# Kernel tuning notes

Measured on AMD Instinct MI355X. Metric: run time of the kernel, lower is better.

The kernel has to match this reference:

```python
"""Hybrid bidirectional encoder layer: Hymba-style parallel head groups (short gated convolution + grouped-query attention with QK-norm and 2-D axial rotary) sharing one input and one output projection, followed by a PEER product-key expert-retrieval channel mixer. 16 learned meta tokens are prepended to every sequence and dropped from the output.

Inputs:  x_prompt (BATCH, SEQ, D_MODEL), x_sample (DEC_BATCH, DEC_SEQ, D_MODEL), weights (leading DEPTH axis).
Outputs: (y_prompt (BATCH, SEQ, D_MODEL), y_sample (DEC_BATCH, DEC_SEQ, D_MODEL)).
"""
import jax, jax.numpy as jnp
from jax import lax

D_MODEL = 1024
BATCH = 16
SEQ = 2048
DEPTH = 1
DEC_BATCH = 8
DEC_SEQ = 2048

N_META = 16
GRID_W = 64
CONV_WIDTH = 512
CONV_GROUPS = 8
CONV_KERNEL = 3
N_HEADS = 8
N_KV_HEADS = 2
Q_PER_KV = N_HEADS // N_KV_HEADS
HEAD_DIM = 64
AXIS_DIM = HEAD_DIM // 2
ROPE_THETA = 10000.0
Q_BLOCK = 128
ATTN_WIDTH = N_HEADS * HEAD_DIM
KV_WIDTH = N_KV_HEADS * HEAD_DIM
MIX_WIDTH = CONV_WIDTH + ATTN_WIDTH
IN_WIDTH = 3 * CONV_WIDTH + ATTN_WIDTH + 2 * KV_WIDTH
IN_SPLITS = [CONV_WIDTH, 2 * CONV_WIDTH, 3 * CONV_WIDTH,
             3 * CONV_WIDTH + ATTN_WIDTH, 3 * CONV_WIDTH + ATTN_WIDTH + KV_WIDTH]
PEER_HEADS = 8
PEER_NKEYS = 128
PEER_EXPERTS = PEER_NKEYS * PEER_NKEYS
PEER_QDIM = 256
PEER_HALF = PEER_QDIM // 2
PEER_TOPK = 16
PEER_CHUNK = 256
EPS = 1e-6


def rmsnorm(x, g):
    x32 = x.astype(jnp.float32)
    y = x32 * lax.rsqrt(jnp.mean(x32 * x32, axis=-1, keepdims=True) + EPS)
    return (y * g.astype(jnp.float32)).astype(x.dtype)


def group_rmsnorm(x, g, n_groups):
    shp = x.shape
    x32 = x.astype(jnp.float32).reshape(shp[:-1] + (n_groups, shp[-1] // n_groups))
    y = x32 * lax.rsqrt(jnp.mean(x32 * x32, axis=-1, keepdims=True) + EPS)
    return (y.reshape(shp) * g.astype(jnp.float32)).astype(x.dtype)


def axial_rope_tables(n_tokens):
    rows = n_tokens // GRID_W
    row_ids = jnp.repeat(jnp.arange(rows, dtype=jnp.int32), GRID_W)
    col_ids = jnp.tile(jnp.arange(GRID_W, dtype=jnp.int32), rows)
    meta = jnp.zeros((N_META,), jnp.int32)
    row = jnp.concatenate([meta, row_ids]).astype(jnp.float32)
    col = jnp.concatenate([meta, col_ids]).astype(jnp.float32)
    freqs = ROPE_THETA ** (-jnp.arange(0, AXIS_DIM, 2, dtype=jnp.float32) / AXIS_DIM)
    ang_r = row[:, None] * freqs[None, :]
    ang_c = col[:, None] * freqs[None, :]
    return (jnp.cos(ang_r), jnp.sin(ang_r), jnp.cos(ang_c), jnp.sin(ang_c))


def _rotate(x, cos, sin):
    half = x.shape[-1] // 2
    x1, x2 = x[..., :half], x[..., half:]
    cos = cos[None, :, None, :]
    sin = sin[None, :, None, :]
    return jnp.concatenate([x1 * cos - x2 * sin, x2 * cos + x1 * sin], axis=-1)


def apply_axial_rope(x, tables):
    cos_r, sin_r, cos_c, sin_c = tables
    x32 = x.astype(jnp.float32)
    out = jnp.concatenate([_rotate(x32[..., :AXIS_DIM], cos_r, sin_r),
                           _rotate(x32[..., AXIS_DIM:], cos_c, sin_c)], axis=-1)
    return out.astype(x.dtype)


def attend_block(qb, k, v):
    s = jnp.einsum('bqgrd,bkgd->bgrqk', qb, k, preferred_element_type=jnp.float32) * (HEAD_DIM ** -0.5)
    p = jax.nn.softmax(s, axis=-1).astype(v.dtype)
    return jnp.einsum('bgrqk,bkgd->bqgrd', p, v)


def gqa_attention(q, k, v):
    Bx, L = q.shape[0], q.shape[1]
    n = L - N_META
    out_meta = attend_block(q[:, :N_META], k, v)
    q_real = q[:, N_META:].reshape(Bx, n // Q_BLOCK, Q_BLOCK, N_KV_HEADS, Q_PER_KV, HEAD_DIM)
    q_real = jnp.moveaxis(q_real, 1, 0)
    out_real = lax.map(lambda qb: attend_block(qb, k, v), q_real)
    out_real = jnp.moveaxis(out_real, 0, 1).reshape(Bx, n, N_KV_HEADS, Q_PER_KV, HEAD_DIM)
    return jnp.concatenate([out_meta, out_real], axis=1)


def depthwise_conv3(u, w):
    up = jnp.pad(u, ((0, 0), (1, 1), (0, 0)))
    return up[:, :-2] * w[0] + up[:, 1:-1] * w[1] + up[:, 2:] * w[2]


def peer_ffn(x, wq, subkeys, u_tab, v_tab):
    Bx, L, D = x.shape
    T = Bx * L
    xf = x.reshape(T, D)
    q = (xf @ wq).reshape(T, PEER_HEADS, 2, PEER_HALF)
    s = jnp.einsum('thpc,hpnc->thpn', q, subkeys, preferred_element_type=jnp.float32)
    sv, si = lax.top_k(s, PEER_TOPK)
    cand = (sv[..., 0, :, None] + sv[..., 1, None, :]).reshape(T, PEER_HEADS, PEER_TOPK * PEER_TOPK)
    cand_idx = (si[..., 0, :, None] * PEER_NKEYS + si[..., 1, None, :]).reshape(T, PEER_HEADS, PEER_TOPK * PEER_TOPK)
    cv, cp = lax.top_k(cand, PEER_TOPK)
    eidx = jnp.take_along_axis(cand_idx, cp, axis=-1)
    gates = jax.nn.softmax(cv, axis=-1).astype(x.dtype)
    pad = (-T) % PEER_CHUNK
    nc = (T + pad) // PEER_CHUNK
    xp = jnp.pad(xf, ((0, pad), (0, 0))).reshape(nc, PEER_CHUNK, D)
    ip = jnp.pad(eidx, ((0, pad), (0, 0), (0, 0))).reshape(nc, PEER_CHUNK, PEER_HEADS, PEER_TOPK)
    gp = jnp.pad(gates, ((0, pad), (0, 0), (0, 0))).reshape(nc, PEER_CHUNK, PEER_HEADS, PEER_TOPK)

    def chunk(args):
        xc, ic, gc = args
        uc = jnp.take(u_tab, ic, axis=0)
        a = jax.nn.gelu(jnp.einsum('thkd,td->thk', uc, xc), approximate=False) * gc
        vc = jnp.take(v_tab, ic, axis=0)
        return jnp.einsum('thk,thkd->td', a, vc)

    out = lax.map(chunk, (xp, ip, gp))
    return out.reshape(nc * PEER_CHUNK, D)[:T].reshape(Bx, L, D)


def layer(h, tables, norm_mix_g, w_in, conv_w, q_norm_g, k_norm_g, conv_out_g, attn_out_g,
          w_out, norm_ffn_g, peer_wq, peer_subkeys, peer_u, peer_v):
    Bx, L, _ = h.shape
    xn = rmsnorm(h, norm_mix_g)
    z = xn @ w_in
    gate_b, gate_c, hc, q, k, v = jnp.split(z, IN_SPLITS, axis=-1)
    y_conv = gate_b * depthwise_conv3(gate_c * hc, conv_w)
    y_conv = group_rmsnorm(y_conv, conv_out_g, CONV_GROUPS)
    q = rmsnorm(q.reshape(Bx, L, N_HEADS, HEAD_DIM), q_norm_g)
    k = rmsnorm(k.reshape(Bx, L, N_KV_HEADS, HEAD_DIM), k_norm_g)
    q = apply_axial_rope(q, tables).reshape(Bx, L, N_KV_HEADS, Q_PER_KV, HEAD_DIM)
    k = apply_axial_rope(k, tables)
    v = v.reshape(Bx, L, N_KV_HEADS, HEAD_DIM)
    y_attn = gqa_attention(q, k, v).reshape(Bx, L, ATTN_WIDTH)
    y_attn = group_rmsnorm(y_attn, attn_out_g, N_HEADS)
    h = h + jnp.concatenate([y_conv, y_attn], axis=-1) @ w_out
    h = h + peer_ffn(rmsnorm(h, norm_ffn_g), peer_wq, peer_subkeys, peer_u, peer_v)
    return h


def encode(x, meta_tokens, norm_mix_g, w_in, conv_w, q_norm_g, k_norm_g, conv_out_g, attn_out_g,
           w_out, norm_ffn_g, peer_wq, peer_subkeys, peer_u, peer_v):
    Bx, n, _ = x.shape
    meta = jnp.broadcast_to(meta_tokens.astype(x.dtype)[None], (Bx, N_META, D_MODEL))
    h = jnp.concatenate([meta, x], axis=1)
    tables = axial_rope_tables(n)
    for l in range(DEPTH):
        h = layer(h, tables, norm_mix_g[l], w_in[l], conv_w[l], q_norm_g[l], k_norm_g[l],
                  conv_out_g[l], attn_out_g[l], w_out[l], norm_ffn_g[l], peer_wq[l],
                  peer_subkeys[l], peer_u[l], peer_v[l])
    return h[:, N_META:]


def setup_inputs(seed: int = 0) -> dict:
    key = jax.random.key(seed)
    ks = jax.random.split(key, 16)
    nrm = jax.random.normal
    f32 = jnp.float32
    return {
        'x_prompt': nrm(ks[0], (BATCH, SEQ, D_MODEL), f32),
        'x_sample': nrm(ks[1], (DEC_BATCH, DEC_SEQ, D_MODEL), f32),
        'meta_tokens': nrm(ks[2], (N_META, D_MODEL), f32),
        'norm_mix_g': 1.0 + 0.05 * nrm(ks[3], (DEPTH, D_MODEL), f32),
        'w_in': nrm(ks[4], (DEPTH, D_MODEL, IN_WIDTH), f32) * D_MODEL ** -0.5,
        'conv_w': nrm(ks[5], (DEPTH, CONV_KERNEL, CONV_WIDTH), f32) * CONV_KERNEL ** -0.5,
        'q_norm_g': 1.0 + 0.05 * nrm(ks[6], (DEPTH, HEAD_DIM), f32),
        'k_norm_g': 1.0 + 0.05 * nrm(ks[7], (DEPTH, HEAD_DIM), f32),
        'conv_out_g': 1.0 + 0.05 * nrm(ks[8], (DEPTH, CONV_WIDTH), f32),
        'attn_out_g': 1.0 + 0.05 * nrm(ks[9], (DEPTH, ATTN_WIDTH), f32),
        'w_out': nrm(ks[10], (DEPTH, MIX_WIDTH, D_MODEL), f32) * MIX_WIDTH ** -0.5,
        'norm_ffn_g': 1.0 + 0.05 * nrm(ks[11], (DEPTH, D_MODEL), f32),
        'peer_wq': nrm(ks[12], (DEPTH, D_MODEL, PEER_HEADS * PEER_QDIM), f32) * D_MODEL ** -0.5,
        'peer_subkeys': nrm(ks[13], (DEPTH, PEER_HEADS, 2, PEER_NKEYS, PEER_HALF), f32) * PEER_HALF ** -0.5,
        'peer_u': nrm(ks[14], (DEPTH, PEER_EXPERTS, D_MODEL), f32) * D_MODEL ** -0.5,
        'peer_v': nrm(ks[15], (DEPTH, PEER_EXPERTS, D_MODEL), f32) * 0.25,
    }


def reference(x_prompt, x_sample, meta_tokens, norm_mix_g, w_in, conv_w, q_norm_g, k_norm_g,
              conv_out_g, attn_out_g, w_out, norm_ffn_g, peer_wq, peer_subkeys, peer_u, peer_v):
    y_prompt = encode(x_prompt, meta_tokens, norm_mix_g, w_in, conv_w, q_norm_g, k_norm_g,
                      conv_out_g, attn_out_g, w_out, norm_ffn_g, peer_wq, peer_subkeys, peer_u, peer_v)
    y_sample = encode(x_sample, meta_tokens, norm_mix_g, w_in, conv_w, q_norm_g, k_norm_g,
                      conv_out_g, attn_out_g, w_out, norm_ffn_g, peer_wq, peer_subkeys, peer_u, peer_v)
    return (y_prompt, y_sample)
```

## Files before the change

kernel.hip:

```cpp
#include <hip/hip_runtime.h>
#include <hip/hip_cooperative_groups.h>
#include <cstdint>
#include <cstdio>
namespace cg = cooperative_groups;

#ifndef MK_N_LAUNCHES
#define MK_N_LAUNCHES 1
#endif

typedef unsigned short bf16_t;
typedef short bf16x8 __attribute__((ext_vector_type(8)));
typedef float f32x4 __attribute__((ext_vector_type(4)));
typedef unsigned u32x4 __attribute__((ext_vector_type(4)));
typedef unsigned u32x2 __attribute__((ext_vector_type(2)));
#define LAS __attribute__((address_space(3)))

constexpr int NB = 24, NBP = 16, SEQ = 2048, DM = 1024, NTOK = NB * SEQ;
constexpr int NMETA = 16, INW = 2304, KROWS = 2112;
constexpr int NKEYS = SEQ + NMETA;
constexpr int PQ = 2048;
constexpr float EPS = 1e-6f;
constexpr float C2 = 0.125f * 1.4426950408889634f;
constexpr int NWAVES = 8, NTHR = 512;
constexpr int LDS_BYTES = 163840;
constexpr int NPHASE = 11;

constexpr size_t MiB = 1u << 20;
constexpr size_t WS_CTL = 0;
constexpr size_t WS_WIN = 1 * MiB;
constexpr size_t WS_WOUT = 6 * MiB;
constexpr size_t WS_WQ = 8 * MiB;
constexpr size_t WS_SUBK = 12 * MiB;
constexpr size_t WS_ZMETA = 12 * MiB + 512 * 1024;
constexpr size_t WS_ROPE = WS_ZMETA + 256 * 1024;
constexpr size_t WS_UT = 13 * MiB;
constexpr size_t WS_USC = 29 * MiB, WS_VSC = WS_USC + 64 * 1024;
constexpr size_t WS_SS = WS_USC + 256 * 1024;
constexpr size_t SLICE4 = (size_t)16384 * 128;
constexpr size_t WS_XA = 32 * MiB;
constexpr size_t WS_EI = WS_XA, WS_GT = WS_XA + 12 * MiB;
constexpr size_t WS_Z = 128 * MiB;
constexpr size_t WS_HB = WS_Z;
constexpr size_t WS_QP = WS_Z + 96 * MiB;
constexpr size_t WS_PB = WS_QP;
constexpr size_t WS_AB = WS_PB + (size_t)4 * 49152 * 128 * 4;
constexpr size_t WS_Q = 416 * MiB;
constexpr size_t WS_X8 = WS_Q;
constexpr size_t WS_KB = 464 * MiB;
constexpr size_t WS_VB = 477 * MiB;
constexpr size_t WS_END = 490 * MiB;
constexpr float X8SCALE = 8.0f;
constexpr float WQSCALE = 64.0f;
constexpr float A8SCALE = 256.0f;

struct Args {
    const float* xp; const float* xs; const float* meta; const float* g_mix; const float* w_in; const float* conv_w;
    const float* qg; const float* kg; const float* conv_g; const float* attn_g; const float* w_out; const float* g_ffn;
    const float* wq; const float* subk; const float* pu; const float* pv;
    float* out; unsigned char* ws; int ph_lo, ph_hi;
};

__device__ __forceinline__ unsigned f2bf(float f) { unsigned u = __builtin_bit_cast(unsigned, f); return (u + 0x7fffu + ((u >> 16) & 1u)) >> 16; }
typedef float f32x2_pk __attribute__((ext_vector_type(2))); typedef __bf16 bf16x2_pk __attribute__((ext_vector_type(2)));
__device__ __forceinline__ unsigned pk2(float lo, float hi) { const f32x2_pk v = {lo, hi}; const bf16x2_pk b = __builtin_convertvector(v, bf16x2_pk); return __builtin_bit_cast(unsigned, b); }
__device__ __forceinline__ float bflo(unsigned w) { return __builtin_bit_cast(float, w << 16); }
__device__ __forceinline__ float bfhi(unsigned w) { return __builtin_bit_cast(float, w & 0xffff0000u); }
__device__ __forceinline__ float bf2f(bf16_t h) { return __builtin_bit_cast(float, (unsigned)h << 16); }
__device__ __forceinline__ void unpack8(u32x4 w, float* f) {
    f[0] = bflo(w.x); f[1] = bfhi(w.x); f[2] = bflo(w.y); f[3] = bfhi(w.y); f[4] = bflo(w.z); f[5] = bfhi(w.z); f[6] = bflo(w.w); f[7] = bfhi(w.w);
}
__device__ __forceinline__ u32x4 pack8(const float* f) { u32x4 w; w.x = pk2(f[0], f[1]); w.y = pk2(f[2], f[3]); w.z = pk2(f[4], f[5]); w.w = pk2(f[6], f[7]); return w; }
__device__ __forceinline__ float wave_sum(float v) {
#pragma unroll
    for (int o = 1; o < 64; o <<= 1) v += __shfl_xor(v, o);
    return v;
}
__device__ __forceinline__ float wave_max(float v) {
#pragma unroll
    for (int o = 1; o < 64; o <<= 1) v = fmaxf(v, __shfl_xor(v, o));
    return v;
}
__device__ __forceinline__ const float* xrow_ptr(const Args& a, int r) { return r < NBP * SEQ ? a.xp + (size_t)r * DM : a.xs + (size_t)(r - NBP * SEQ) * DM; }

__device__ __forceinline__ int permin(int n  ) {
    if (n >= 512 && n < 1536) { const int hc = (n - 512) >> 9, c = (n - 512) & 511; return 512 + (c >> 7) * 256 + hc * 128 + (c & 127); }
    if (n >= 1536 && n < 2048) { const int c = n - 1536, hh = c >> 6, half = (c >> 5) & 1; return 1536 + 256 * (hh >> 2) + 128 * half + 32 * (hh & 3) + (c & 31); }
    if (n >= 2048) { const int c = n - 2048, s = c >> 6, half = (c >> 5) & 1; return 2048 + 128 * half + 32 * s + (c & 31); }
    return n; }
__device__ __forceinline__ void p0_transpose_item(const float* W, int K, int N, bf16_t* WT, float* scr, int item, int lane, const float* gk = nullptr  , bool dperm = false) {
    const int nblk = N / 32, kb = item / nblk, nb = item % nblk, k0 = 64 * kb, n0 = 32 * nb, nd0 = dperm ? permin(n0) : n0;
#pragma unroll 8
    for (int i = 0; i < 32; ++i) { const int kk = 2 * i + (lane >> 5); scr[kk * 33 + (lane & 31)] = W[(size_t)(k0 + kk) * N + n0 + (lane & 31)] * (gk ? gk[k0 + kk] : 1.0f); }
    asm volatile("s_waitcnt lgkmcnt(0)" ::: "memory");
    const int c = lane & 7;
#pragma unroll
    for (int j = 0; j < 4; ++j) { const int n = (lane >> 3) + 8 * j; const float* s = scr + (8 * c) * 33 + n;
// ... 55 lines not shown
        if (lane == 0) scale[row] = s;
#pragma unroll
        for (int j = 0; j < 4; ++j) v[j] = vn[j];
    }
}
__device__ __forceinline__ void p0_prologue(const Args& a, unsigned char* lds, int tid, int lane, int wave) {
    const int G = gridDim.x, gw = blockIdx.x * NWAVES + wave, NGW = G * NWAVES;
    float* ldsf = (float*)lds;
    if (blockIdx.x < INW / 64) {
        float* xm = ldsf;
        float* red = ldsf + 16 * 1024;
#pragma unroll
        for (int rr = 0; rr < 2; ++rr) { const int r = 2 * wave + rr; f32x4 v[4]; float ss = 0.f;
#pragma unroll
            for (int j = 0; j < 4; ++j) { v[j] = *(const f32x4*)(a.meta + (size_t)r * DM + (lane + 64 * j) * 4); ss += v[j].x * v[j].x + v[j].y * v[j].y + v[j].z * v[j].z + v[j].w * v[j].w; }
            const float rstd = 1.0f / sqrtf(wave_sum(ss) * (1.0f / DM) + EPS);
#pragma unroll
            for (int j = 0; j < 4; ++j) { const int c = (lane + 64 * j) * 4; const f32x4 g = *(const f32x4*)(a.g_mix + c); *(f32x4*)(xm + r * 1024 + c) = v[j] * rstd * g; }
        }
        __syncthreads();
        const int n0 = blockIdx.x * 64, k0 = wave * 128;
        float acc[16];
#pragma unroll
        for (int r = 0; r < 16; ++r) acc[r] = 0.f;
        for (int kb = k0; kb < k0 + 128; kb += 16) { float wv[16];
#pragma unroll
            for (int q = 0; q < 16; ++q) wv[q] = a.w_in[(size_t)(kb + q) * INW + n0 + lane];
#pragma unroll
            for (int q = 0; q < 16; ++q)
#pragma unroll
                for (int r = 0; r < 16; ++r) acc[r] += xm[r * 1024 + kb + q] * wv[q]; }
#pragma unroll
        for (int r = 0; r < 16; ++r) red[(wave * 16 + r) * 64 + lane] = acc[r];
        __syncthreads();
        float* zmeta = (float*)(a.ws + WS_ZMETA);
        for (int o = tid; o < 1024; o += NTHR) { const int r = o >> 6, c = o & 63; float s = 0.f;
#pragma unroll
            for (int w = 0; w < 8; ++w) s += red[(w * 16 + r) * 64 + c];
            zmeta[r * INW + n0 + c] = s; }
        __syncthreads();
    }
    if (blockIdx.x == INW / 64) {
        float* rope = (float*)(a.ws + WS_ROPE);
        for (int i = tid; i < 64 * 16; i += NTHR) { const int pos = i >> 4, f = i & 15;
            const float freq = exp2f(-(float)f * (13.287712379549449f / 16.0f)); const float rev = (float)pos * freq * 0.15915494309189535f; const float fr = rev - floorf(rev);
            rope[2 * i] = __builtin_amdgcn_cosf(fr); rope[2 * i + 1] = __builtin_amdgcn_sinf(fr); }
    }
    if ((int)blockIdx.x > INW / 64 || G <= INW / 64 + 1) {
        float* scr = ldsf + wave * (64 * 33);
        constexpr int I_IN = (DM / 64) * (INW / 32), I_OUT = (DM / 64) * (DM / 32), I_WQ = (DM / 64) * (PQ / 32);
        const int first = (G <= INW / 64 + 1) ? 0 : INW / 64 + 1, nw = (G - first) * NWAVES;
        for (int it = ((int)blockIdx.x - first) * NWAVES + wave; it < I_IN + I_OUT + I_WQ; it += nw) {
            int r = it;
            if (r < I_IN) { p0_transpose_item(a.w_in, DM, INW, (bf16_t*)(a.ws + WS_WIN), scr, r, lane, nullptr, true); continue; } r -= I_IN;
            if (r < I_OUT) { p0_transpose_item(a.w_out, DM, DM, (bf16_t*)(a.ws + WS_WOUT), scr, r, lane); continue; } r -= I_OUT;
            p0_transpose_item_fp8(a.wq, DM, PQ, a.ws + WS_WQ, scr, r, lane, a.g_ffn, WQSCALE);
        }
    }
    {
        const size_t gtid = (size_t)blockIdx.x * NTHR + tid, nth = (size_t)G * NTHR;
        cast_region(a.subk, (bf16_t*)(a.ws + WS_SUBK), (size_t)16 * 128 * 128, gtid, nth);
        for (size_t i = gtid; i < (size_t)NTOK; i += nth) ((float*)(a.ws + WS_SS))[i] = 0.f;
    }
    {
        bf16_t* XA = (bf16_t*)(a.ws + WS_XA);
        f32x4 g[4], v[4], vn[4];
#pragma unroll
        for (int j = 0; j < 4; ++j) g[j] = *(const f32x4*)(a.g_mix + (lane + 64 * j) * 4);
        if (gw < NTOK) { const float* xr = xrow_ptr(a, gw);
#pragma unroll
            for (int j = 0; j < 4; ++j) v[j] = __builtin_nontemporal_load((const f32x4*)(xr + (lane + 64 * j) * 4)); }
        for (int r = gw; r < NTOK; r += NGW) {
            { const float* xn = xrow_ptr(a, r + NGW < NTOK ? r + NGW : r);
#pragma unroll
              for (int j = 0; j < 4; ++j) vn[j] = __builtin_nontemporal_load((const f32x4*)(xn + (lane + 64 * j) * 4)); }
            float ss = 0.f;
#pragma unroll
            for (int j = 0; j < 4; ++j) ss += v[j].x * v[j].x + v[j].y * v[j].y + v[j].z * v[j].z + v[j].w * v[j].w;
            const float rstd = 1.0f / sqrtf(wave_sum(ss) * (1.0f / DM) + EPS);
#pragma unroll
            for (int j = 0; j < 4; ++j) { const int c = (lane + 64 * j) * 4; const f32x4 o = v[j] * rstd * g[j];
                u32x2 w; w.x = pk2(o.x, o.y); w.y = pk2(o.z, o.w); *(u32x2*)(XA + (size_t)r * DM + c) = w; }
#pragma unroll
            for (int j = 0; j < 4; ++j) v[j] = vn[j];
        }
    }
}

constexpr int ZW = 1024;
struct P2In { u32x4 w[4]; };
__device__ __forceinline__ void p2_load(P2In& in, const bf16_t* ZB, int r, int lane) {
    const int t = r & 2047, c0 = lane * 8; const bf16_t* zr = ZB + (size_t)r * ZW;
    const bf16_t* zp = (t > 0) ? zr - ZW : zr; const bf16_t* zn = (t < SEQ - 1) ? zr + ZW : zr;
    in.w[0] = *(const u32x4*)(zr + c0); in.w[1] = *(const u32x4*)(zr + 512 + c0); in.w[2] = *(const u32x4*)(zp + 512 + c0); in.w[3] = *(const u32x4*)(zn + 512 + c0);
}
__device__ __forceinline__ void p2_pass(const Args& a, int lane, int gw, int NGW) {
    const bf16_t* ZB = (const bf16_t*)(a.ws + WS_Z); const float* zmeta = (const float*)(a.ws + WS_ZMETA);
    bf16_t* XA = (bf16_t*)(a.ws + WS_XA);
    const int c0 = lane * 8;
    float cw0[8], cw1[8], cw2[8], cgn[8];
#pragma unroll
    for (int j = 0; j < 8; ++j) { cw0[j] = a.conv_w[c0 + j]; cw1[j] = a.conv_w[512 + c0 + j]; cw2[j] = a.conv_w[1024 + c0 + j]; cgn[j] = a.conv_g[c0 + j]; }
    P2In cur, nxt, nx2;
    if (gw < NTOK) { p2_load(cur, ZB, gw, lane); p2_load(nxt, ZB, gw + NGW < NTOK ? gw + NGW : gw, lane); }
    for (int it = gw; it < NTOK; it += NGW) {
        {
            const int r = it, t = r & 2047;
            { const int rn = it + 2 * NGW < NTOK ? it + 2 * NGW : it; p2_load(nx2, ZB, rn, lane); }
            float gb[8], uc[8], up[8], un[8];
            unpack8(cur.w[0], gb); unpack8(cur.w[1], uc); unpack8(cur.w[2], up);
            if (t == 0) {
#pragma unroll
                for (int j = 0; j < 8; ++j) up[j] = zmeta[15 * INW + 512 + c0 + j] * zmeta[15 * INW + 1024 + c0 + j]; }
            unpack8(cur.w[3], un);
#pragma unroll
            for (int j = 0; j < 8; ++j) un[j] = (t < SEQ - 1) ? un[j] : 0.f;
            float y[8], ss = 0.f;
#pragma unroll
            for (int j = 0; j < 8; ++j) { y[j] = gb[j] * (up[j] * cw0[j] + uc[j] * cw1[j] + un[j] * cw2[j]); ss += y[j] * y[j]; }
            ss += __shfl_xor(ss, 1); ss += __shfl_xor(ss, 2); ss += __shfl_xor(ss, 4);
            const float rstd = 1.0f / sqrtf(ss * (1.0f / 64.0f) + EPS);
#pragma unroll
            for (int j = 0; j < 8; ++j) y[j] = y[j] * rstd * cgn[j];
            *(u32x4*)(XA + (size_t)r * DM + c0) = pack8(y);
            cur = nxt; nxt = nx2;
        }
    }
}
__device__ __forceinline__ void kv_meta_rows(const Args& a, int lane, int gw, int NGW) {
    const float* zmeta = (const float*)(a.ws + WS_ZMETA); bf16_t* KB = (bf16_t*)(a.ws + WS_KB); bf16_t* VB = (bf16_t*)(a.ws + WS_VB);
    const int i = lane & 7;
    for (int it = NTOK + gw; it < NTOK + NB * 64; it += NGW) {
        {
            const int it2 = it - NTOK, b = it2 >> 6, j64 = it2 & 63; const int l16 = lane & 15, g = l16 >> 3;
            float k[8], v[8];
            if (j64 < NMETA) {
                const float* zm = zmeta + j64 * INW; float ss = 0.f;
#pragma unroll
                for (int j = 0; j < 8; ++j) { k[j] = zm[2048 + l16 * 8 + j]; v[j] = zm[2176 + l16 * 8 + j]; ss += k[j] * k[j]; }
                ss += __shfl_xor(ss, 1); ss += __shfl_xor(ss, 2); ss += __shfl_xor(ss, 4);
                const float rstd = 1.0f / sqrtf(ss * (1.0f / 64.0f) + EPS);
#pragma unroll
                for (int j = 0; j < 8; ++j) k[j] = k[j] * rstd * a.kg[i * 8 + j];
            } else {
#pragma unroll
                for (int j = 0; j < 8; ++j) { k[j] = 0.f; v[j] = 0.f; }
            }
            const size_t krow = ((size_t)(b * 2 + g) * KROWS + SEQ + j64) * 64 + i * 8;
            if (lane < 16) *(u32x4*)(KB + krow) = pack8(k);
            else if (lane < 32) *(u32x4*)(VB + krow) = pack8(v);
        }
// ... 368 lines not shown
#pragma unroll
                    for (int bj = 0; bj < 2; ++bj) { const f32x4 v0 = acc[ai][bj][m][0], v1 = acc[ai][bj][m][1];
                        u32x4 w; w.x = cvt_pk_bf16(v0[0], v0[1]); w.y = cvt_pk_bf16(v0[2], v0[3]); w.z = cvt_pk_bf16(v1[0], v1[1]); w.w = cvt_pk_bf16(v1[2], v1[3]);
                        *(u32x4*)(rowp + bj * HALF) = w; } }
        } else if (pn < 6) {
            const int col0 = 512 + 128 * (pn - 2) + wc * 32 + 8 * fq;
#pragma unroll
            for (int ai = 0; ai < 2; ++ai)
#pragma unroll
                for (int m = 0; m < 4; ++m) { const f32x4 v0 = acc[ai][0][m][0] * acc[ai][1][m][0], v1 = acc[ai][0][m][1] * acc[ai][1][m][1];
                    u32x4 w; w.x = cvt_pk_bf16(v0[0], v0[1]); w.y = cvt_pk_bf16(v0[2], v0[3]); w.z = cvt_pk_bf16(v1[0], v1[1]); w.w = cvt_pk_bf16(v1[2], v1[3]);
                    *(u32x4*)(O + (size_t)(row0 + ai * HALF + m * 16) * 1024 + col0) = w; }
        } else if (pn < 8) {
            float g0[8], g1[8];
#pragma unroll
            for (int e = 0; e < 8; ++e) { g0[e] = qg[8 * fq + e] * C2; g1[e] = qg[32 + 8 * fq + e] * C2; }
            const int hh = 4 * (pn - 6) + wc;
#pragma unroll
            for (int ai = 0; ai < 2; ++ai)
#pragma unroll
                for (int m = 0; m < 4; ++m) { const int r = row0 + ai * HALF + m * 16;
                    head_row<true>(acc[ai][0][m][0], acc[ai][0][m][1], acc[ai][1][m][0], acc[ai][1][m][1], g0, g1, r & 2047, fq, QB + (size_t)r * 512 + hh * 64 + 8 * fq); }
        } else {
            float g0[8], g1[8];
#pragma unroll
            for (int e = 0; e < 8; ++e) { g0[e] = kg[8 * fq + e]; g1[e] = kg[32 + 8 * fq + e]; }
            const int g = wc & 1;
#pragma unroll
            for (int ai = 0; ai < 2; ++ai)
#pragma unroll
                for (int m = 0; m < 4; ++m) { const int r = row0 + ai * HALF + m * 16, b = r >> 11, t = r & 2047; const size_t krow = ((size_t)(b * 2 + g) * KROWS + t) * 64 + 8 * fq;
                    if (wc < 2) head_row<true>(acc[ai][0][m][0], acc[ai][0][m][1], acc[ai][1][m][0], acc[ai][1][m][1], g0, g1, t, fq, KB + krow);
                    else head_row<false>(acc[ai][0][m][0], acc[ai][0][m][1], acc[ai][1][m][0], acc[ai][1][m][1], g0, g1, t, fq, VB + krow); }
        }
    }
};
struct EpiBf16 {
    static constexpr bool PERM = true, AFTER_DRAIN = false;
    bf16_t* O; int ldc; float scale;
    __device__ __forceinline__ void operator()(const f32x4 (&acc)[2][2][4][2], const Unit& u, int wr, int wc, int fr, int fq) const {
        const int row0 = u.pm * BM + wr * 64 + fr; const int col0 = u.pn * BM + wc * 32 + 8 * fq;
#pragma unroll
        for (int ai = 0; ai < 2; ++ai)
#pragma unroll
            for (int m = 0; m < 4; ++m) { bf16_t* rowp = O + (size_t)(row0 + ai * HALF + m * 16) * ldc + col0;
#pragma unroll
                for (int bj = 0; bj < 2; ++bj) { const f32x4 v0 = acc[ai][bj][m][0] * scale, v1 = acc[ai][bj][m][1] * scale;
                    u32x4 w; w.x = cvt_pk_bf16(v0[0], v0[1]); w.y = cvt_pk_bf16(v0[2], v0[3]); w.z = cvt_pk_bf16(v1[0], v1[1]); w.w = cvt_pk_bf16(v1[2], v1[3]);
                    *(u32x4*)(rowp + bj * HALF) = w; } }
    }
};
struct EpiResidNorm {
    static constexpr bool PERM = true, AFTER_DRAIN = false;
    const float* xp; const float* xs; float* out; int split_row; bf16_t* hb; unsigned char* h8; float* ss; float x8scale;
    __device__ __forceinline__ const float* xrow(int r, int col0) const { return (r < split_row ? xp + (size_t)r * 1024 : xs + (size_t)(r - split_row) * 1024) + col0; }
    __device__ __forceinline__ void operator()(const f32x4 (&acc)[2][2][4][2], const Unit& u, int wr, int wc, int fr, int fq) const {
        const int col0 = u.pn * BM + wc * 32 + 8 * fq, rbase = u.pm * BM + wr * 64 + fr;
        f32x4 xv[4][2][2];
#pragma unroll
        for (int m = 0; m < 4; ++m) { const float* xr = xrow(rbase + m * 16, col0);
#pragma unroll
            for (int bj = 0; bj < 2; ++bj) { xv[m][bj][0] = *(const f32x4*)(xr + bj * HALF); xv[m][bj][1] = *(const f32x4*)(xr + bj * HALF + 4); } }
#pragma unroll
        for (int ai = 0; ai < 2; ++ai)
#pragma unroll
            for (int m = 0; m < 4; ++m) { const int r = rbase + ai * HALF + m * 16;
                bf16_t* brow = hb + (size_t)r * 1024 + col0; unsigned char* qrow = h8 + (size_t)r * 1024 + col0; float s = 0.f;
                f32x4 h[2][2];
#pragma unroll
                for (int bj = 0; bj < 2; ++bj) { h[bj][0] = xv[m][bj][0] + acc[ai][bj][m][0]; h[bj][1] = xv[m][bj][1] + acc[ai][bj][m][1]; }
                if (ai == 0) { const float* xr = xrow(r + HALF, col0);
#pragma unroll
                    for (int bj = 0; bj < 2; ++bj) { xv[m][bj][0] = *(const f32x4*)(xr + bj * HALF); xv[m][bj][1] = *(const f32x4*)(xr + bj * HALF + 4); } }
#pragma unroll
                for (int bj = 0; bj < 2; ++bj) { const f32x4 h0 = h[bj][0], h1 = h[bj][1];
                    u32x4 wb; wb.x = cvt_pk_bf16(h0[0], h0[1]); wb.y = cvt_pk_bf16(h0[2], h0[3]); wb.z = cvt_pk_bf16(h1[0], h1[1]); wb.w = cvt_pk_bf16(h1[2], h1[3]); *(u32x4*)(brow + bj * HALF) = wb;
                    unsigned w0 = (unsigned)__builtin_amdgcn_cvt_pk_fp8_f32(h0[0] * x8scale, h0[1] * x8scale, 0, false); w0 = (unsigned)__builtin_amdgcn_cvt_pk_fp8_f32(h0[2] * x8scale, h0[3] * x8scale, (int)w0, true);
                    unsigned w1 = (unsigned)__builtin_amdgcn_cvt_pk_fp8_f32(h1[0] * x8scale, h1[1] * x8scale, 0, false); w1 = (unsigned)__builtin_amdgcn_cvt_pk_fp8_f32(h1[2] * x8scale, h1[3] * x8scale, (int)w1, true);
                    *(u32x2*)(qrow + bj * HALF) = (u32x2){w0, w1};
                    s += ((h0[0] * h0[0] + h0[1] * h0[1]) + (h0[2] * h0[2] + h0[3] * h0[3])) + ((h1[0] * h1[0] + h1[1] * h1[1]) + (h1[2] * h1[2] + h1[3] * h1[3])); }
                s += __shfl_xor(s, 16); s += __shfl_xor(s, 32);
                if (fq == 0) atomicAdd(ss + r, s); }
    }
};
struct EpiResid {
    static constexpr bool PERM = false, AFTER_DRAIN = false;
    const float* xp; const float* xs; float* out; int split_row;
    __device__ __forceinline__ void operator()(const f32x4 (&acc)[2][2][4][2], const Unit& u, int wr, int wc, int fr, int fq) const {
        const int col0 = u.pn * BM + wc * 32 + 4 * fq;
#pragma unroll
        for (int ai = 0; ai < 2; ++ai)
#pragma unroll
            for (int m = 0; m < 4; ++m) { const int r = u.pm * BM + ai * HALF + wr * 64 + m * 16 + fr;
                const float* xr = (r < split_row ? xp + (size_t)r * 1024 : xs + (size_t)(r - split_row) * 1024) + col0; float* orow = out + (size_t)r * 1024 + col0;
#pragma unroll
                for (int bj = 0; bj < 2; ++bj)
#pragma unroll
                    for (int n = 0; n < 2; ++n) { const f32x4 bs = *(const f32x4*)(xr + bj * HALF + n * 16); *(f32x4*)(orow + bj * HALF + n * 16) = bs + acc[ai][bj][m][n]; } }
    }
};

template <class Epi, class Sched, bool ALIGN_EPI = false, bool SP2 = false, bool FP8 = false>
__device__ __forceinline__ void gemm_phase(PG8_LAS unsigned char* lds, const Gemm g, const Sched& S, const Epi& E) {
    const int tid = threadIdx.x, wid = __builtin_amdgcn_readfirstlane(tid >> 6), lane = tid & 63, wr = wid >> 2, wc = wid & 3, fr = lane & 15, fq = lane >> 4;
    const int K = g.K, nt = K / BK;
    unsigned voffA[2], voffB[2];
#pragma unroll
    for (int i = 0; i < 2; ++i) { int R, C; stage_rc(tid * 16 + i * 8192, R, C); const int Rb = Epi::PERM ? ((R & ~31) + perm32(R & 31)) : R;
        voffA[i] = (unsigned)(R * K + C) * 2u; voffB[i] = (unsigned)(Rb * K + C) * 2u; }
    const size_t kstep = (size_t)(BK * 2);
    const size_t hstep = (size_t)HALF * K * 2;
    const size_t tstep = 2 * hstep;
    const unsigned ldsw = (unsigned)wid * 1024u;
    const int aoff = lds_byte(wr * 64 + fr, fq * 8), boff = lds_byte(wc * 32 + fr, fq * 8);
#define PG8_SA(b, h) (((b) * 2 + (h)) * HTB)
#define PG8_SB(b, h) ((4 + (b) * 2 + (h)) * HTB)
#define PG8_STAGE(bufoff, gbase, voff) do { _Pragma("unroll") for (int _i = 0; _i < 2; ++_i) \
        __builtin_amdgcn_global_load_lds((const unsigned*)((const char*)(gbase) + (voff)[_i]), (PG8_LAS unsigned*)(lds + (bufoff) + ldsw + _i * 8192), 16, 0, 0); } while (0)
#define PG8_LDA(dst, b, h) do { if constexpr (FP8) { _Pragma("unroll") for (int m = 0; m < 4; ++m) dst##8[m] = __builtin_shufflevector(*(const PG8_LAS v4i_t*)(lds + PG8_SA(b, h) + aoff + m * 2048), *(const PG8_LAS v4i_t*)(lds + PG8_SA(b, h) + aoff + m * 2048 + 1024), 0, 1, 2, 3, 4, 5, 6, 7); } \
        else { _Pragma("unroll") for (int m = 0; m < 4; ++m) _Pragma("unroll") for (int k = 0; k < 2; ++k) dst[m][k] = *(const PG8_LAS bf16x8*)(lds + PG8_SA(b, h) + aoff + m * 2048 + k * 1024); } } while (0)
#define PG8_LDB(dst, b, h) do { if constexpr (FP8) { _Pragma("unroll") for (int n = 0; n < 2; ++n) dst##8[n] = __builtin_shufflevector(*(const PG8_LAS v4i_t*)(lds + PG8_SB(b, h) + boff + n * 2048), *(const PG8_LAS v4i_t*)(lds + PG8_SB(b, h) + boff + n * 2048 + 1024), 0, 1, 2, 3, 4, 5, 6, 7); } \
        else { _Pragma("unroll") for (int n = 0; n < 2; ++n) _Pragma("unroll") for (int k = 0; k < 2; ++k) dst[n][k] = *(const PG8_LAS bf16x8*)(lds + PG8_SB(b, h) + boff + n * 2048 + k * 1024); } } while (0)
#define PG8_MMA(ai, bj, At, Bt) do { __builtin_amdgcn_s_setprio(1); _Pragma("unroll") for (int m = 0; m < 4; ++m) _Pragma("unroll") for (int n = 0; n < 2; ++n) { \
        if constexpr (FP8) { asm volatile("v_mfma_scale_f32_16x16x128_f8f6f4 %0, %1, %2, %0, %3, %3 op_sel_hi:[0,0,0]" : "+v"(acc[ai][bj][m][n]) : "v"(Bt##8[n]), "v"(At##8[m]), "v"(mfma_one)); } \
        else { _Pragma("unroll") for (int k = 0; k < 2; ++k) acc[ai][bj][m][n] = __builtin_amdgcn_mfma_f32_16x16x32_bf16(Bt[n][k], At[m][k], acc[ai][bj][m][n], 0, 0, 0); } } __builtin_amdgcn_s_setprio(0); } while (0)
#define PG8_WAIT_V(n) asm volatile("s_waitcnt vmcnt(" #n ")" ::: "memory")
// ... 385 lines not shown
}

__device__ __forceinline__ void xcd_barrier(const XcdBarrier& b) {
    asm volatile("s_waitcnt vmcnt(0)" ::: "memory");
    __syncthreads();
    if (threadIdx.x == 0) {
        unsigned* bar = b.bar;
        __builtin_amdgcn_s_waitcnt(0);
        unsigned nloc = b.st[0], nx = b.st[1];
        if (nloc == 0u) { xcd_barrier_complete(bar, b.x, nloc, nx); b.st[0] = nloc; b.st[1] = nx; }
        const unsigned old = xb_add(&bar[XB_XSUB(b.x)], 1u);
        const unsigned gen = old / nloc;
        if (old + 1u == (gen + 1u) * nloc) {
            __builtin_amdgcn_fence(__ATOMIC_RELEASE, "agent");
            asm volatile("s_waitcnt vmcnt(0)" ::: "memory");
            const unsigned og = xb_add(&bar[XB_TOP], 1u);
            const unsigned tg = og / nx;
            if (og + 1u == (tg + 1u) * nx) xb_add(&bar[XB_TOPGEN], 1u);
            else XB_SPIN(xb_ld(&bar[XB_TOPGEN]) == tg, bar);
            __builtin_amdgcn_fence(__ATOMIC_ACQUIRE, "agent");
            xb_add(&bar[XB_XGEN(b.x)], 1u);
            asm volatile("s_waitcnt vmcnt(0)" ::: "memory");
        } else {
            XB_SPIN(xb_ld(&bar[XB_XGEN(b.x)]) == gen, bar);
            __builtin_amdgcn_fence(__ATOMIC_ACQUIRE, "agent");
            asm volatile("s_waitcnt vmcnt(0)" ::: "memory");
        }
    }
    __syncthreads();
}


__global__ void __launch_bounds__(NTHR, 2) enc_fwd(Args a) {
    extern __shared__ __attribute__((aligned(16))) unsigned char lds[];
    cg::grid_group grid = cg::this_grid();
    const int tid = threadIdx.x, lane = tid & 63, wave = __builtin_amdgcn_readfirstlane(tid >> 6);
    const int G = gridDim.x, gw = blockIdx.x * NWAVES + wave, NGW = G * NWAVES;
    const int lo = a.ph_lo, hi = a.ph_hi;
    volatile LAS unsigned* MISC = (volatile LAS unsigned*)((LAS unsigned char*)lds + LDS_BYTES - 64);
    if (tid < 16) MISC[tid] = 0u;
    __syncthreads();
    (void)xcd_barrier_post((unsigned*)(a.ws + WS_CTL) + 4096, MISC);
#define IN(k) (lo <= (k) && (k) < hi)
#ifndef PROBE_X2
#define PROBE_X2 -1
#endif
#define REP(k) for (int rep_ = 0; rep_ < ((k) == PROBE_X2 ? 2 : 1); ++rep_)
#define SEAM(k) do { if (IN(k) && IN((k) + 1)) { if (lo > 1000) grid.sync();   { XcdBarrier bar_; bar_.bar = (unsigned*)(a.ws + WS_CTL) + 4096; bar_.x = xb_xcc_id(); bar_.st = MISC; xcd_barrier(bar_); } } } while (0)
    if (IN(0)) REP(0) { p0_prologue(a, lds, tid, lane, wave); } SEAM(0);
    if (IN(1)) REP(1) { pg8::Gemm g{(const bf16_t*)(a.ws + WS_XA), (const bf16_t*)(a.ws + WS_WIN), NTOK, INW, DM}; pg8::StaticOrder S; S.init(NTOK, INW, G, (int)blockIdx.x);
        pg8::EpiInProj E{(bf16_t*)(a.ws + WS_Z), (bf16_t*)(a.ws + WS_Q), (bf16_t*)(a.ws + WS_KB), (bf16_t*)(a.ws + WS_VB), (const float*)(a.ws + WS_ROPE), a.qg, a.kg};
        kv_meta_rows(a, lane, gw, NGW);
        pg8::gemm_phase<pg8::EpiInProj, pg8::StaticOrder, true, true>((LAS unsigned char*)lds, g, S, E); } SEAM(1);
    if (IN(3)) REP(3) { const attn_body::AttnTensors AT{(const attn_body::bf16*)(a.ws + WS_Q), (const attn_body::bf16*)(a.ws + WS_KB), (const attn_body::bf16*)(a.ws + WS_VB), (attn_body::bf16*)(a.ws + WS_XA) + 512, a.attn_g};
        const attn_body::StaticOrder S(G, (int)blockIdx.x);
        auto side = [&]() { p2_pass(a, lane, gw, NGW);
            __syncthreads(); };
        attn_body::attn_phase<attn_body::StaticOrder>((char*)lds, AT, S, (int)((blockIdx.x >> 3) * 6) >> 5, side); } SEAM(3);
    if (IN(4)) REP(4) { pg8::Gemm g{(const bf16_t*)(a.ws + WS_XA), (const bf16_t*)(a.ws + WS_WOUT), NTOK, DM, DM}; pg8::StaticOrder S; S.init(NTOK, DM, G, (int)blockIdx.x);
        pg8::EpiResidNorm E{a.xp, a.xs, a.out, NBP * SEQ, (bf16_t*)(a.ws + WS_HB), a.ws + WS_X8, (float*)(a.ws + WS_SS), X8SCALE};
        pg8::gemm_phase<pg8::EpiResidNorm, pg8::StaticOrder, true, true>((LAS unsigned char*)lds, g, S, E); } SEAM(4);
    if (IN(6)) REP(6) { pg8::Gemm g{(const bf16_t*)(a.ws + WS_X8), (const bf16_t*)(a.ws + WS_WQ), NTOK, PQ, DM / 2}; pg8::StaticOrder S; S.init(NTOK, PQ, G, (int)blockIdx.x);
        pg8::EpiBf16 E{(bf16_t*)(a.ws + WS_QP), PQ, 1.0f / (X8SCALE * WQSCALE)};
        pg8::gemm_phase<pg8::EpiBf16, pg8::StaticOrder, true, true, true>((LAS unsigned char*)lds, g, S, E); } SEAM(6);
    if (IN(7)) REP(7) { p7_topk(a, lds, tid, lane, wave);
        table_fp4<false>(a.pu, a.ws + WS_UT, (float*)(a.ws + WS_USC), a.g_ffn, gw, NGW, lane);
        table_fp4<true>(a.pv, a.ws + WS_UT + 4 * SLICE4, (float*)(a.ws + WS_VSC), nullptr, gw, NGW, lane);
        __syncthreads(); } SEAM(7);
    if (IN(8)) REP(8) { p8a_u(a, lane, wave); } SEAM(8);
    if (IN(9)) REP(9) { p8c_combine(a, lds, tid); __syncthreads(); } SEAM(9);
    if (IN(10)) REP(10) { p8b_v(a, lds, lane, wave, rep_ == ((10 == PROBE_X2) ? 1 : 0)); }
#undef IN
#undef SEAM
}

extern "C" void kernel_launch(void* const* d_in, const int* in_sizes, int n_in, void* d_out, int out_size, void* d_ws, size_t ws_size, hipStream_t stream) {
    static int grid = 0;
    if (grid == 0) {
        if (n_in != 16 || out_size != NTOK * DM || ws_size < WS_END) { fprintf(stderr, "kernel_launch: unexpected shapes (n_in %d out %d ws %zu)\n", n_in, out_size, ws_size); grid = -1; return; }
        int dev = 0, cus = 0, per_cu = 0;
        (void)hipGetDevice(&dev); (void)hipDeviceGetAttribute(&cus, hipDeviceAttributeMultiprocessorCount, dev);
        (void)hipFuncSetAttribute((const void*)enc_fwd, hipFuncAttributeMaxDynamicSharedMemorySize, LDS_BYTES);
        (void)hipOccupancyMaxActiveBlocksPerMultiprocessor(&per_cu, (const void*)enc_fwd, NTHR, LDS_BYTES);
        if (per_cu < 1) { fprintf(stderr, "kernel_launch: occupancy query says %d blocks/CU\n", per_cu); per_cu = 1; }
        (void)hipGetLastError();
        grid = cus * 1;
    }
    if (grid < 0) return;
    (void)hipMemsetAsync((char*)d_ws + WS_CTL, 0, 64 * 1024, stream);
    Args a{};
    a.xp = (const float*)d_in[0]; a.xs = (const float*)d_in[1]; a.meta = (const float*)d_in[2]; a.g_mix = (const float*)d_in[3]; a.w_in = (const float*)d_in[4];
    a.conv_w = (const float*)d_in[5]; a.qg = (const float*)d_in[6]; a.kg = (const float*)d_in[7]; a.conv_g = (const float*)d_in[8]; a.attn_g = (const float*)d_in[9];
    a.w_out = (const float*)d_in[10]; a.g_ffn = (const float*)d_in[11]; a.wq = (const float*)d_in[12]; a.subk = (const float*)d_in[13]; a.pu = (const float*)d_in[14]; a.pv = (const float*)d_in[15];
    a.out = (float*)d_out; a.ws = (unsigned char*)d_ws;
    constexpr int NL = MK_N_LAUNCHES;
    for (int li = 0; li < NL; ++li) {
        a.ph_lo = (NL == 1) ? 0 : li; a.ph_hi = (NL == 1) ? NPHASE : li + 1;
        void* args[] = {&a};
        hipError_t e = hipLaunchCooperativeKernel((const void*)enc_fwd, dim3(grid), dim3(NTHR), args, LDS_BYTES, stream);
        if (e != hipSuccess) { fprintf(stderr, "kernel_launch: launch %d failed: %s\n", li, hipGetErrorString(e)); break; }
    }
}
```

Baseline: 1.354 ms.

## Reconstruct residual from bf16 normalized input and saved rstd instead of fp32 reload

```diff
diff --git a/kernel.hip b/kernel.hip
--- a/kernel.hip
+++ b/kernel.hip
@@ -37,11 +37,13 @@
 constexpr size_t WS_USC = 29 * MiB, WS_VSC = WS_USC + 64 * 1024;
 constexpr size_t WS_SS = WS_USC + 256 * 1024;
 constexpr size_t SLICE4 = (size_t)16384 * 128;
+constexpr size_t WS_RS1 = WS_SS + 256 * 1024;
 constexpr size_t WS_XA = 32 * MiB;
 constexpr size_t WS_EI = WS_XA, WS_GT = WS_XA + 12 * MiB;
 constexpr size_t WS_Z = 128 * MiB;
 constexpr size_t WS_HB = WS_Z;
 constexpr size_t WS_QP = WS_Z + 96 * MiB;
+constexpr size_t WS_YA = WS_QP;
 constexpr size_t WS_PB = WS_QP;
 constexpr size_t WS_AB = WS_PB + (size_t)4 * 49152 * 128 * 4;
 constexpr size_t WS_Q = 416 * MiB;
@@ -203,7 +205,7 @@
         const int first = (G <= INW / 64 + 1) ? 0 : INW / 64 + 1, nw = (G - first) * NWAVES;
         for (int it = ((int)blockIdx.x - first) * NWAVES + wave; it < I_IN + I_OUT + I_WQ; it += nw) {
             int r = it;
-            if (r < I_IN) { p0_transpose_item(a.w_in, DM, INW, (bf16_t*)(a.ws + WS_WIN), scr, r, lane, nullptr, true); continue; } r -= I_IN;
+            if (r < I_IN) { p0_transpose_item(a.w_in, DM, INW, (bf16_t*)(a.ws + WS_WIN), scr, r, lane, a.g_mix, true); continue; } r -= I_IN;
             if (r < I_OUT) { p0_transpose_item(a.w_out, DM, DM, (bf16_t*)(a.ws + WS_WOUT), scr, r, lane); continue; } r -= I_OUT;
             p0_transpose_item_fp8(a.wq, DM, PQ, a.ws + WS_WQ, scr, r, lane, a.g_ffn, WQSCALE);
         }
@@ -214,10 +216,8 @@
         for (size_t i = gtid; i < (size_t)NTOK; i += nth) ((float*)(a.ws + WS_SS))[i] = 0.f;
     }
     {
-        bf16_t* XA = (bf16_t*)(a.ws + WS_XA);
-        f32x4 g[4], v[4], vn[4];
-#pragma unroll
-        for (int j = 0; j < 4; ++j) g[j] = *(const f32x4*)(a.g_mix + (lane + 64 * j) * 4);
+        bf16_t* XA = (bf16_t*)(a.ws + WS_XA); float* RS1 = (float*)(a.ws + WS_RS1);
+        f32x4 v[4], vn[4];
         if (gw < NTOK) { const float* xr = xrow_ptr(a, gw);
 #pragma unroll
             for (int j = 0; j < 4; ++j) v[j] = __builtin_nontemporal_load((const f32x4*)(xr + (lane + 64 * j) * 4)); }
@@ -230,8 +230,9 @@
             for (int j = 0; j < 4; ++j) ss += v[j].x * v[j].x + v[j].y * v[j].y + v[j].z * v[j].z + v[j].w * v[j].w;
             const float rstd = 1.0f / sqrtf(wave_sum(ss) * (1.0f / DM) + EPS);
 #pragma unroll
-            for (int j = 0; j < 4; ++j) { const int c = (lane + 64 * j) * 4; const f32x4 o = v[j] * rstd * g[j];
+            for (int j = 0; j < 4; ++j) { const int c = (lane + 64 * j) * 4; const f32x4 o = v[j] * rstd;
                 u32x2 w; w.x = pk2(o.x, o.y); w.y = pk2(o.z, o.w); *(u32x2*)(XA + (size_t)r * DM + c) = w; }
+            if (lane == 0) RS1[r] = rstd;
 #pragma unroll
             for (int j = 0; j < 4; ++j) v[j] = vn[j];
         }
@@ -247,7 +248,7 @@
 }
 __device__ __forceinline__ void p2_pass(const Args& a, int lane, int gw, int NGW) {
     const bf16_t* ZB = (const bf16_t*)(a.ws + WS_Z); const float* zmeta = (const float*)(a.ws + WS_ZMETA);
-    bf16_t* XA = (bf16_t*)(a.ws + WS_XA);
+    bf16_t* XA = (bf16_t*)(a.ws + WS_YA);
     const int c0 = lane * 8;
     float cw0[8], cw1[8], cw2[8], cgn[8];
 #pragma unroll
@@ -722,26 +723,26 @@
 };
 struct EpiResidNorm {
     static constexpr bool PERM = true, AFTER_DRAIN = false;
-    const float* xp; const float* xs; float* out; int split_row; bf16_t* hb; unsigned char* h8; float* ss; float x8scale;
-    __device__ __forceinline__ const float* xrow(int r, int col0) const { return (r < split_row ? xp + (size_t)r * 1024 : xs + (size_t)(r - split_row) * 1024) + col0; }
+    const bf16_t* xh; const float* rs1; bf16_t* hb; unsigned char* h8; float* ss; float x8scale;
     __device__ __forceinline__ void operator()(const f32x4 (&acc)[2][2][4][2], const Unit& u, int wr, int wc, int fr, int fq) const {
         const int col0 = u.pn * BM + wc * 32 + 8 * fq, rbase = u.pm * BM + wr * 64 + fr;
-        f32x4 xv[4][2][2];
-#pragma unroll
-        for (int m = 0; m < 4; ++m) { const float* xr = xrow(rbase + m * 16, col0);
-#pragma unroll
-            for (int bj = 0; bj < 2; ++bj) { xv[m][bj][0] = *(const f32x4*)(xr + bj * HALF); xv[m][bj][1] = *(const f32x4*)(xr + bj * HALF + 4); } }
+        u32x4 xv[4][2]; float ir[2][4];
+#pragma unroll
+        for (int m = 0; m < 4; ++m) { ir[0][m] = rs1[rbase + m * 16]; ir[1][m] = rs1[rbase + HALF + m * 16];
+#pragma unroll
+            for (int bj = 0; bj < 2; ++bj) xv[m][bj] = *(const u32x4*)(xh + (size_t)(rbase + m * 16) * 1024 + col0 + bj * HALF); }
 #pragma unroll
         for (int ai = 0; ai < 2; ++ai)
 #pragma unroll
-            for (int m = 0; m < 4; ++m) { const int r = rbase + ai * HALF + m * 16;
+            for (int m = 0; m < 4; ++m) { const int r = rbase + ai * HALF + m * 16; const float iv = 1.0f / ir[ai][m];
                 bf16_t* brow = hb + (size_t)r * 1024 + col0; unsigned char* qrow = h8 + (size_t)r * 1024 + col0; float s = 0.f;
                 f32x4 h[2][2];
 #pragma unroll
-                for (int bj = 0; bj < 2; ++bj) { h[bj][0] = xv[m][bj][0] + acc[ai][bj][m][0]; h[bj][1] = xv[m][bj][1] + acc[ai][bj][m][1]; }
-                if (ai == 0) { const float* xr = xrow(r + HALF, col0);
-#pragma unroll
-                    for (int bj = 0; bj < 2; ++bj) { xv[m][bj][0] = *(const f32x4*)(xr + bj * HALF); xv[m][bj][1] = *(const f32x4*)(xr + bj * HALF + 4); } }
+                for (int bj = 0; bj < 2; ++bj) { const u32x4 xw = xv[m][bj];
+                    h[bj][0] = (f32x4){bflo(xw.x), bfhi(xw.x), bflo(xw.y), bfhi(xw.y)} * iv + acc[ai][bj][m][0]; h[bj][1] = (f32x4){bflo(xw.z), bfhi(xw.z), bflo(xw.w), bfhi(xw.w)} * iv + acc[ai][bj][m][1]; }
+                if (ai == 0) {
+#pragma unroll
+                    for (int bj = 0; bj < 2; ++bj) xv[m][bj] = *(const u32x4*)(xh + (size_t)(r + HALF) * 1024 + col0 + bj * HALF); }
 #pragma unroll
                 for (int bj = 0; bj < 2; ++bj) { const f32x4 h0 = h[bj][0], h1 = h[bj][1];
                     u32x4 wb; wb.x = cvt_pk_bf16(h0[0], h0[1]); wb.y = cvt_pk_bf16(h0[2], h0[3]); wb.z = cvt_pk_bf16(h1[0], h1[1]); wb.w = cvt_pk_bf16(h1[2], h1[3]); *(u32x4*)(brow + bj * HALF) = wb;
@@ -1233,13 +1234,13 @@
         pg8::EpiInProj E{(bf16_t*)(a.ws + WS_Z), (bf16_t*)(a.ws + WS_Q), (bf16_t*)(a.ws + WS_KB), (bf16_t*)(a.ws + WS_VB), (const float*)(a.ws + WS_ROPE), a.qg, a.kg};
         kv_meta_rows(a, lane, gw, NGW);
         pg8::gemm_phase<pg8::EpiInProj, pg8::StaticOrder, true, true>((LAS unsigned char*)lds, g, S, E); } SEAM(1);
-    if (IN(3)) REP(3) { const attn_body::AttnTensors AT{(const attn_body::bf16*)(a.ws + WS_Q), (const attn_body::bf16*)(a.ws + WS_KB), (const attn_body::bf16*)(a.ws + WS_VB), (attn_body::bf16*)(a.ws + WS_XA) + 512, a.attn_g};
+    if (IN(3)) REP(3) { const attn_body::AttnTensors AT{(const attn_body::bf16*)(a.ws + WS_Q), (const attn_body::bf16*)(a.ws + WS_KB), (const attn_body::bf16*)(a.ws + WS_VB), (attn_body::bf16*)(a.ws + WS_YA) + 512, a.attn_g};
         const attn_body::StaticOrder S(G, (int)blockIdx.x);
         auto side = [&]() { p2_pass(a, lane, gw, NGW);
             __syncthreads(); };
         attn_body::attn_phase<attn_body::StaticOrder>((char*)lds, AT, S, (int)((blockIdx.x >> 3) * 6) >> 5, side); } SEAM(3);
-    if (IN(4)) REP(4) { pg8::Gemm g{(const bf16_t*)(a.ws + WS_XA), (const bf16_t*)(a.ws + WS_WOUT), NTOK, DM, DM}; pg8::StaticOrder S; S.init(NTOK, DM, G, (int)blockIdx.x);
-        pg8::EpiResidNorm E{a.xp, a.xs, a.out, NBP * SEQ, (bf16_t*)(a.ws + WS_HB), a.ws + WS_X8, (float*)(a.ws + WS_SS), X8SCALE};
+    if (IN(4)) REP(4) { pg8::Gemm g{(const bf16_t*)(a.ws + WS_YA), (const bf16_t*)(a.ws + WS_WOUT), NTOK, DM, DM}; pg8::StaticOrder S; S.init(NTOK, DM, G, (int)blockIdx.x);
+        pg8::EpiResidNorm E{(const bf16_t*)(a.ws + WS_XA), (const float*)(a.ws + WS_RS1), (bf16_t*)(a.ws + WS_HB), a.ws + WS_X8, (float*)(a.ws + WS_SS), X8SCALE};
         pg8::gemm_phase<pg8::EpiResidNorm, pg8::StaticOrder, true, true>((LAS unsigned char*)lds, g, S, E); } SEAM(4);
     if (IN(6)) REP(6) { pg8::Gemm g{(const bf16_t*)(a.ws + WS_X8), (const bf16_t*)(a.ws + WS_WQ), NTOK, PQ, DM / 2}; pg8::StaticOrder S; S.init(NTOK, PQ, G, (int)blockIdx.x);
         pg8::EpiBf16 E{(bf16_t*)(a.ws + WS_QP), PQ, 1.0f / (X8SCALE * WQSCALE)};
```

Result: no change. 1.354 ms (-0.1%).
